# Kernel optimization log

Hardware: AMD Instinct MI355X
Metric: run time of the kernel (lower is better)

## Reference

```python
"""One layer of a bidirectional hybrid encoder trunk with parallel head groups.

Inputs:
  x    (BATCH, SEQ, D_MODEL)  residual stream
  mem  (BATCH, 256, D_MODEL)  fixed memory tokens
  per-layer parameters stacked on a leading DEPTH axis, plus a final RMSNorm gain.
Output:
  (BATCH, SEQ, D_MODEL)

Layer l:
  h = RMSNorm(x)
  [ret_q | ret_k | ret_v | ret_g | attn_q | attn_k | attn_v] = h @ W_in   (one combined projection)
  group A: bidirectional multi-scale retention (chunkwise recurrent, forward + backward scans,
           separate decays), per-head GroupNorm, swish gate
  group B: GQA with per-head RMS-normalised q/k, 2-D axial rotary, bidirectional,
           swept over 128-query blocks
  x = x + concat(A, B) @ W_out
  x = x + CrossAttn(RMSNorm(x), RMSNorm(mem))          (4 heads, 256 memory tokens)
  x = x + relu(RMSNorm(x) @ W_up)^2 @ W_down            (squared-ReLU MLP)
return RMSNorm(x)
"""
import jax, jax.numpy as jnp
from jax import lax

D_MODEL = 2048
BATCH = 2
SEQ = 8192
DEPTH = 1

HEAD_DIM = 128
MIX_WIDTH = D_MODEL
RET_WIDTH = MIX_WIDTH // 2
ATTN_WIDTH = MIX_WIDTH - RET_WIDTH
RET_HEADS = RET_WIDTH // HEAD_DIM
ATTN_HEADS = ATTN_WIDTH // HEAD_DIM
ATTN_KV_HEADS = ATTN_HEADS // 4
KV_WIDTH = ATTN_KV_HEADS * HEAD_DIM
IN_WIDTH = 4 * RET_WIDTH + ATTN_WIDTH + 2 * KV_WIDTH
RET_CHUNK = 128
Q_BLOCK = 128
GRID_W = 64
AXIS_DIM = HEAD_DIM // 2
ROPE_THETA = 10000.0
MEM_TOKENS = 256
CROSS_HEADS = 4
CROSS_HEAD_DIM = 128
CROSS_WIDTH = CROSS_HEADS * CROSS_HEAD_DIM
D_FF = 4 * D_MODEL
NORM_EPS = 1e-6


def rms_norm(x, w):
    xf = x.astype(jnp.float32)
    y = xf * lax.rsqrt(jnp.mean(xf * xf, axis=-1, keepdims=True) + NORM_EPS)
    return (y * w.astype(jnp.float32)).astype(x.dtype)


def axial_rope_tables(seq_len):
    """cos/sin tables (SEQ, AXIS_DIM//2) for row index t // GRID_W and column index t % GRID_W."""
    rows = seq_len // GRID_W
    row = jnp.repeat(jnp.arange(rows, dtype=jnp.float32), GRID_W)
    col = jnp.tile(jnp.arange(GRID_W, dtype=jnp.float32), rows)
    inv_freq = 1.0 / (ROPE_THETA ** (jnp.arange(0, AXIS_DIM, 2, dtype=jnp.float32) / AXIS_DIM))
    ang_r = row[:, None] * inv_freq[None, :]
    ang_c = col[:, None] * inv_freq[None, :]
    return (jnp.cos(ang_r), jnp.sin(ang_r), jnp.cos(ang_c), jnp.sin(ang_c))


def _rope_half(x, cos, sin):
    x1, x2 = jnp.split(x, 2, axis=-1)
    cos = cos.astype(x.dtype)
    sin = sin.astype(x.dtype)
    return jnp.concatenate([x1 * cos - x2 * sin, x2 * cos + x1 * sin], axis=-1)


def apply_axial_rope(x, rope):
    """x (..., S, HEAD_DIM): first half of dims rotated by row, second half by column."""
    cos_r, sin_r, cos_c, sin_c = rope
    xr, xc = jnp.split(x, 2, axis=-1)
    return jnp.concatenate([_rope_half(xr, cos_r, sin_r), _rope_half(xc, cos_c, sin_c)], axis=-1)


def retention_one_direction(q, k, v, log_gamma, strict):
    """Chunkwise-recurrent retention over increasing positions.
    q, k (B,H,S,dk), v (B,H,S,dv) float32; log_gamma (H,) float32 (negative).
    out_n = sum_{m<=n (or m<n if strict)} gamma^(n-m) (q_n . k_m) v_m
    """
    B, H, S, dk = q.shape
    dv = v.shape[-1]
    n_chunks = S // RET_CHUNK

    def to_chunks(t):
        return t.reshape(B, H, n_chunks, RET_CHUNK, t.shape[-1]).transpose(2, 0, 1, 3, 4)

    qc, kc, vc = to_chunks(q), to_chunks(k), to_chunks(v)
    idx = jnp.arange(RET_CHUNK, dtype=jnp.float32)
    rel = idx[:, None] - idx[None, :]
    mask = rel > 0 if strict else rel >= 0
    lg = log_gamma[:, None, None]
    decay_inner = jnp.where(mask[None], jnp.exp(lg * jnp.where(mask, rel, 0.0)[None]), 0.0)
    decay_query = jnp.exp(log_gamma[:, None] * (idx + 1.0)[None, :])[..., None]
    decay_key = jnp.exp(log_gamma[:, None] * (RET_CHUNK - 1.0 - idx)[None, :])[..., None]
    decay_chunk = jnp.exp(log_gamma * RET_CHUNK)[:, None, None]

    def step(state, inp):
        q_i, k_i, v_i = inp
        scores = jnp.einsum('bhnd,bhmd->bhnm', q_i, k_i) * decay_inner
        out = jnp.einsum('bhnm,bhmv->bhnv', scores, v_i)
        out = out + jnp.einsum('bhnd,bhdv->bhnv', q_i, state) * decay_query
        state = state * decay_chunk + jnp.einsum('bhmd,bhmv->bhdv', k_i * decay_key, v_i)
        return state, out

    state0 = jnp.zeros((B, H, dk, dv), jnp.float32)
    _, out = lax.scan(step, state0, (qc, kc, vc))
    return out.transpose(1, 2, 0, 3, 4).reshape(B, H, S, dv)


def bidirectional_retention(q, k, v, log_gamma_fwd, log_gamma_bwd):
    """Forward scan (includes the diagonal) + backward scan (strictly future), separate decays."""
    fwd = retention_one_direction(q, k, v, log_gamma_fwd, strict=False)
    flip = lambda t: jnp.flip(t, axis=2)
    bwd = flip(retention_one_direction(flip(q), flip(k), flip(v), log_gamma_bwd, strict=True))
    return fwd + bwd


def block_gqa_attention(q, k, v):
    """q (B,H,S,d), k/v (B,KVH,S,d); bidirectional softmax attention swept over query blocks.
    Returns (B, S, H*d)."""
    B, H, S, d = q.shape
    kvh = k.shape[1]
    groups = H // kvh
    n_blocks = S // Q_BLOCK
    scale = d ** -0.5
    qb = q.reshape(B, kvh, groups, n_blocks, Q_BLOCK, d).transpose(3, 0, 1, 2, 4, 5)

    def one_block(q_blk):
        s = jnp.einsum('bkgqd,bksd->bkgqs', q_blk, k).astype(jnp.float32) * scale
        p = jax.nn.softmax(s, axis=-1)
        return jnp.einsum('bkgqs,bksd->bkgqd', p.astype(v.dtype), v)

    o = lax.map(one_block, qb)
    return o.transpose(1, 0, 4, 2, 3, 5).reshape(B, S, H * d)


def hybrid_mixer(h, w_in, ret_decay_fwd, ret_decay_bwd, ret_gn_w, ret_gn_b,
                 attn_q_norm_w, attn_k_norm_w, w_out, rope):
    B, S, _ = h.shape
    proj = h @ w_in
    c1 = RET_WIDTH
    c2 = 2 * RET_WIDTH
    c3 = 3 * RET_WIDTH
    c4 = 4 * RET_WIDTH
    c5 = c4 + ATTN_WIDTH
    c6 = c5 + KV_WIDTH
    rq, rk, rv, rg, aq, ak, av = jnp.split(proj, [c1, c2, c3, c4, c5, c6], axis=-1)

    def heads(t, n):
        return t.reshape(B, S, n, HEAD_DIM).transpose(0, 2, 1, 3)

    rq = apply_axial_rope(heads(rq, RET_HEADS), rope).astype(jnp.float32)
    rk = (apply_axial_rope(heads(rk, RET_HEADS), rope).astype(jnp.float32)) * (HEAD_DIM ** -0.5)
    rv = heads(rv, RET_HEADS).astype(jnp.float32)
    log_g_f = -jnp.exp(ret_decay_fwd.astype(jnp.float32))
    log_g_b = -jnp.exp(ret_decay_bwd.astype(jnp.float32))
    y = bidirectional_retention(rq, rk, rv, log_g_f, log_g_b)
    mu = jnp.mean(y, axis=-1, keepdims=True)
    var = jnp.mean(jnp.square(y - mu), axis=-1, keepdims=True)
    y = ((y - mu) * lax.rsqrt(var + NORM_EPS)).transpose(0, 2, 1, 3).reshape(B, S, RET_WIDTH)
    y = y * ret_gn_w.astype(jnp.float32) + ret_gn_b.astype(jnp.float32)
    y_ret = (jax.nn.silu(rg.astype(jnp.float32)) * y).astype(h.dtype)

    aq = apply_axial_rope(rms_norm(heads(aq, ATTN_HEADS), attn_q_norm_w), rope)
    ak = apply_axial_rope(rms_norm(heads(ak, ATTN_KV_HEADS), attn_k_norm_w), rope)
    av = heads(av, ATTN_KV_HEADS)
    y_attn = block_gqa_attention(aq, ak, av)

    return jnp.concatenate([y_ret, y_attn], axis=-1) @ w_out


def memory_cross_attention(h, m, wq, wk, wv, wo):
    B, S, _ = h.shape
    M = m.shape[1]
    q = (h @ wq).reshape(B, S, CROSS_HEADS, CROSS_HEAD_DIM)
    k = (m @ wk).reshape(B, M, CROSS_HEADS, CROSS_HEAD_DIM)
    v = (m @ wv).reshape(B, M, CROSS_HEADS, CROSS_HEAD_DIM)
    s = jnp.einsum('bshd,bmhd->bhsm', q, k).astype(jnp.float32) * (CROSS_HEAD_DIM ** -0.5)
    p = jax.nn.softmax(s, axis=-1)
    o = jnp.einsum('bhsm,bmhd->bshd', p.astype(v.dtype), v).reshape(B, S, CROSS_WIDTH)
    return o @ wo


def setup_inputs(seed: int = 0) -> dict:
    key = jax.random.key(seed)
    ks = jax.random.split(key, 24)

    def w(k, shape, fan_in):
        return jax.random.normal(k, shape, jnp.float32) * (fan_in ** -0.5)

    def gain(k, shape):
        return 1.0 + 0.02 * jax.random.normal(k, shape, jnp.float32)

    base = jnp.log(-jnp.log1p(-(2.0 ** (-(5.0 + jnp.arange(RET_HEADS, dtype=jnp.float32))))))
    return {
        "x": jax.random.normal(ks[0], (BATCH, SEQ, D_MODEL), jnp.float32),
        "mem": jax.random.normal(ks[1], (BATCH, MEM_TOKENS, D_MODEL), jnp.float32),
        "norm_mix_w": gain(ks[2], (DEPTH, D_MODEL)),
        "w_in": w(ks[3], (DEPTH, D_MODEL, IN_WIDTH), D_MODEL),
        "ret_decay_fwd": base[None, :] + 0.05 * jax.random.normal(ks[4], (DEPTH, RET_HEADS), jnp.float32),
        "ret_decay_bwd": base[None, :] + 0.05 * jax.random.normal(ks[5], (DEPTH, RET_HEADS), jnp.float32),
        "ret_gn_w": gain(ks[6], (DEPTH, RET_WIDTH)),
        "ret_gn_b": 0.02 * jax.random.normal(ks[7], (DEPTH, RET_WIDTH), jnp.float32),
        "attn_q_norm_w": gain(ks[8], (DEPTH, HEAD_DIM)),
        "attn_k_norm_w": gain(ks[9], (DEPTH, HEAD_DIM)),
        "w_out": w(ks[10], (DEPTH, MIX_WIDTH, D_MODEL), MIX_WIDTH),
        "norm_cross_w": gain(ks[11], (DEPTH, D_MODEL)),
        "norm_mem_w": gain(ks[12], (DEPTH, D_MODEL)),
        "w_cross_q": w(ks[13], (DEPTH, D_MODEL, CROSS_WIDTH), D_MODEL),
        "w_cross_k": w(ks[14], (DEPTH, D_MODEL, CROSS_WIDTH), D_MODEL),
        "w_cross_v": w(ks[15], (DEPTH, D_MODEL, CROSS_WIDTH), D_MODEL),
        "w_cross_o": w(ks[16], (DEPTH, CROSS_WIDTH, D_MODEL), CROSS_WIDTH),
        "norm_mlp_w": gain(ks[17], (DEPTH, D_MODEL)),
        "w_mlp_up": w(ks[18], (DEPTH, D_MODEL, D_FF), D_MODEL),
        "w_mlp_down": w(ks[19], (DEPTH, D_FF, D_MODEL), D_FF),
        "norm_final_w": gain(ks[20], (D_MODEL,)),
    }


def reference(x, mem, norm_mix_w, w_in, ret_decay_fwd, ret_decay_bwd, ret_gn_w, ret_gn_b,
              attn_q_norm_w, attn_k_norm_w, w_out, norm_cross_w, norm_mem_w,
              w_cross_q, w_cross_k, w_cross_v, w_cross_o, norm_mlp_w,
              w_mlp_up, w_mlp_down, norm_final_w):
    rope = axial_rope_tables(x.shape[1])
    for l in range(DEPTH):
        h = rms_norm(x, norm_mix_w[l])
        x = x + hybrid_mixer(h, w_in[l], ret_decay_fwd[l], ret_decay_bwd[l], ret_gn_w[l], ret_gn_b[l],
                             attn_q_norm_w[l], attn_k_norm_w[l], w_out[l], rope)
        h = rms_norm(x, norm_cross_w[l])
        m = rms_norm(mem, norm_mem_w[l])
        x = x + memory_cross_attention(h, m, w_cross_q[l], w_cross_k[l], w_cross_v[l], w_cross_o[l])
        h = rms_norm(x, norm_mlp_w[l])
        x = x + jnp.square(jax.nn.relu(h @ w_mlp_up[l])) @ w_mlp_down[l]
    return rms_norm(x, norm_final_w)
```

## Files before the change

### kernel.hip

```cpp
#include <hip/hip_runtime.h>
#include <hip/hip_bf16.h>
#include <hip/hip_cooperative_groups.h>
#include <cstdio>
#include <cstdint>
namespace cg = cooperative_groups;
namespace pg8 {
#define PG8_LAS __attribute__((address_space(3)))
typedef unsigned short bf16_t;
typedef short bf16x8 __attribute__((ext_vector_type(8)));
typedef float f32x4 __attribute__((ext_vector_type(4)));
typedef unsigned u32x4 __attribute__((ext_vector_type(4)));
constexpr int BM = 256, BK = 64, HALF = 128, HTB = HALF * BK * 2  , STAGE_BYTES = 8 * HTB, NXCD = 8, WGM = 8;

__host__ __device__ __forceinline__ int lds_byte(int r, int c) { const int st = (r >> 4) * 2 + (c >> 5), rr = r & 15, cc = c & 31, ob = rr * 64 + cc * 2; return st * 1024 + (ob ^ (((ob >> 9) & 1) << 5)); }
__host__ __device__ __forceinline__ void stage_rc(int b, int& R, int& C) { const int st = b / 1024, sb = b % 1024, swz = sb ^ (((sb >> 9) & 1) << 5); R = (st >> 1) * 16 + swz / 64; C = (st & 1) * 32 + (swz % 64) / 2; }
__host__ __device__ __forceinline__ int perm32(int rho) { const int n = rho >> 4, i = rho & 15; return 8 * (i >> 2) + 4 * n + (i & 3); }

struct Unit { int pm, pn; };
struct Gemm { const bf16_t* A; const bf16_t* Bt; int M, N, K, lda; };

struct StaticOrder {
    int nM, nN, nwg, G, c;
    __host__ __device__ void init(int M, int N, int G_, int c_) { nM = M / BM; nN = N / BM; nwg = nM * nN; G = G_; c = c_; }
    __host__ __device__ bool next(int i, Unit& u) const {
// ... 244 lines not shown
  od = __builtin_amdgcn_mfma_f32_32x32x16_bf16(pa3, PK(l3, h3), od, 0, 0, 0);
#undef PK
}
__device__ __forceinline__ void pv_d0(f32x16* o, int vb, bf16x8 pa0, bf16x8 pa1, bf16x8 pa2, bf16x8 pa3) {
  pv_one<0>(o[0], vb, pa0, pa1, pa2, pa3); pv_one<1>(o[1], vb, pa0, pa1, pa2, pa3); pv_one<2>(o[2], vb, pa0, pa1, pa2, pa3); pv_one<3>(o[3], vb, pa0, pa1, pa2, pa3);
}

template <int LDQ, int LDK, int LDO, int VOFF>
__device__ __forceinline__ void attn_dense_body(const bf16* Qb, const bf16* __restrict__ Kh,
                                                bf16* Ob, int seq, char* lds) {
  using St = StageB; using SQ = StageB;
  const int tid = threadIdx.x, wid = tid >> 6, lane = tid & 63, r32 = lane & 31, hi = lane >> 5;
  bf16* V_lds = (bf16*)lds; bf16* K_lds = (bf16*)(lds + 2 * SHM_V);
  float* ws = (float*)(lds + 2 * SHM_V + 2 * SHM_K) + wid * 64; float* li_l = ws; float* al_l = ws + 32;
  float m_reg = -1e30f, l_reg = 0; f32x16 o[4] = {}; bf16x8 qr[8];
  const bf16* Qw = Qb + (long)(wid * QBLK + r32) * LDQ + hi * 8;
#pragma unroll
  for (int d0 = 0; d0 < 8; ++d0) qr[d0] = SQ::tobf(SQ::ld8(Qw + d0 * 16));
  const int sr = tid >> 4, sc = (tid & 15) * 8, vst0 = v_st(sr, sc), vst1 = v_st(32 + sr, sc);
  const int vb0 = (int)(uintptr_t)V_lds + v_rd_base(lane);
  struct { typename St::T vs0, vs1, ks0, ks1; } sr_[SDEPTH];
  const unsigned kvo0 = (unsigned)(sr * LDK + sc) * 2u, kvo1 = kvo0 + 32u * LDK * 2u;
#define SLOAD(i, k0) do { const char* kb_ = (const char*)Kh + (size_t)(k0) * (LDK * 2); \
    sr_[i].vs0 = *(const bf16x8*)(kb_ + kvo0 + VOFF * 2); sr_[i].vs1 = *(const bf16x8*)(kb_ + kvo1 + VOFF * 2); \
    sr_[i].ks0 = *(const bf16x8*)(kb_ + kvo0); sr_[i].ks1 = *(const bf16x8*)(kb_ + kvo1); } while (0)
#define SWRITE(b, i) do { *(bf16x8*)((char*)V_lds + (b) * SHM_V + vst0) = St::tobf(sr_[i].vs0);          \
    *(bf16x8*)((char*)V_lds + (b) * SHM_V + vst1) = St::tobf(sr_[i].vs1); int kc = sc * 2;               \
    *(bf16x8*)((char*)K_lds + (b) * SHM_K + KSWZ(sr, kc)) = St::tobf(sr_[i].ks0);                       \
    *(bf16x8*)((char*)K_lds + (b) * SHM_K + KSWZ(32 + sr, kc)) = St::tobf(sr_[i].ks1); } while (0)
#define SWAIT() do { if constexpr (SDEPTH == 2) asm volatile("s_waitcnt vmcnt(4)" ::: "memory"); else asm volatile("s_waitcnt vmcnt(0)" ::: "memory"); } while (0)
#define RESC(a) do { if (__any((a) < 1.f)) { if (hi == 0) al_l[r32] = (a); asm volatile("s_waitcnt lgkmcnt(0)" ::: "memory"); \
    for (int d = 0; d < 4; ++d) for (int r = 0; r < 16; ++r) o[d][r] *= al_l[crow(r, hi)]; } } while (0)
  f32x16 pA0, pA1, pB0, pB1; float mnA, mnB, alA, alB; bf16x8 pa0, pa1, pa2, pa3; const int NT = seq / KVBLK;
  constexpr int SE = 0, SO = SDEPTH - 1;
  SLOAD(SE, 0); asm volatile("s_waitcnt vmcnt(0)" ::: "memory"); SWRITE(0, SE); __syncthreads();
  qkt(pA0, pA1, K_lds, qr, r32, hi); partialSM(pA0, pA1, m_reg, mnA, alA);
  SLOAD(SO, KVBLK); if constexpr (SDEPTH == 2) { if (2 < NT) SLOAD(SE, 2 * KVBLK); }
  SWAIT(); SWRITE(1, SO); __syncthreads();
  for (int j = 1; j + 1 < NT; j += 2) {
    SBAR(); qkt(pB0, pB1, (bf16*)((char*)K_lds + SHM_K), qr, r32, hi);
    finishSM(pA0, pA1, alA, l_reg, pa0, pa1, pa2, pa3); SBAR();
    SLOAD(SO, (j + SDEPTH) * KVBLK); SBAR();
    pv_d0(o, vb0, pa0, pa1, pa2, pa3); partialSM(pB0, pB1, m_reg, mnB, alB);
    __syncthreads(); SWAIT(); SWRITE(0, SE);
    RESC(alB); __syncthreads();
    SBAR(); qkt(pA0, pA1, K_lds, qr, r32, hi);
    finishSM(pB0, pB1, alB, l_reg, pa0, pa1, pa2, pa3); SBAR();
    if (SDEPTH == 1 || j + 3 < NT) SLOAD(SE, (j + 1 + SDEPTH) * KVBLK); SBAR();
    pv_d0(o, vb0 + (int)SHM_V, pa0, pa1, pa2, pa3); partialSM(pA0, pA1, m_reg, mnA, alA);
    __syncthreads(); SWAIT(); SWRITE(1, SO);
    RESC(alA); __syncthreads();
  }
  SBAR(); qkt(pB0, pB1, (bf16*)((char*)K_lds + SHM_K), qr, r32, hi);
  finishSM(pA0, pA1, alA, l_reg, pa0, pa1, pa2, pa3); SBAR();
  pv_d0(o, vb0, pa0, pa1, pa2, pa3); partialSM(pB0, pB1, m_reg, mnB, alB);
  __syncthreads(); RESC(alB);
  finishSM(pB0, pB1, alB, l_reg, pa0, pa1, pa2, pa3); SBAR();
  pv_d0(o, vb0 + (int)SHM_V, pa0, pa1, pa2, pa3);
  if (hi == 0) li_l[r32] = l_reg; asm volatile("s_waitcnt lgkmcnt(0)" ::: "memory");
  float rli[16];
#pragma unroll
  for (int r = 0; r < 16; ++r) rli[r] = __builtin_amdgcn_rcpf(li_l[crow(r, hi)]);
  unsigned short* Ow = (unsigned short*)Ob + (long)(wid * QBLK) * LDO;
  int hi_o = hi, r32_o = r32; asm volatile("" : "+v"(hi_o), "+v"(r32_o));
  const unsigned lane_off = (unsigned)(4 * hi_o * LDO + r32_o);
#pragma unroll
  for (int r = 0; r < 16; ++r) {
#pragma unroll
    for (int d0 = 0; d0 < 4; ++d0) Ow[lane_off + (unsigned)(((r & 3) + 8 * (r >> 2)) * LDO + d0 * 32)] = (unsigned short)(cvtpk(o[d0][r] * rli[r], 0.f) & 0xffffu); }
#undef SLOAD
#undef SWRITE
#undef SWAIT
#undef RESC
}

}
constexpr int BATCH = 2, SEQ = 8192, DM = 2048, M = BATCH * SEQ, INW = 5632, DFF = 8192, CWID = 512, MEMT = 256, MROWS = BATCH * MEMT;
constexpr int C_RQ = 0, C_RK = 1024, C_RV = 2048, C_RG = 3072, C_AQ = 4096, C_AK = 5120, C_AV = 5376;
constexpr int NCH = 64;
constexpr float EPS = 1e-6f;
constexpr int NWAVES = 8;
constexpr size_t MiB = 1u << 20;
constexpr size_t WS_ROPE = 0;
constexpr size_t WS_SS1 = 1 * MiB, WS_SS2 = 3 * MiB, WS_SS3 = 5 * MiB;
constexpr size_t WS_KVC = 7 * MiB;
constexpr size_t WS_WIN = 8 * MiB, WS_WOUT = 30 * MiB, WS_WQ = 38 * MiB, WS_WKV = 40 * MiB, WS_WO = 44 * MiB, WS_WUP = 46 * MiB, WS_WDN = 78 * MiB;
constexpr size_t WS_XN = 110 * MiB;
constexpr size_t WS_MN = 174 * MiB;
constexpr size_t WS_PROJ = 176 * MiB;
constexpr size_t WS_VT = 352 * MiB;
constexpr size_t WS_ST = 384 * MiB;
constexpr size_t WS_QC = 448 * MiB;
constexpr size_t WS_U = 176 * MiB;
constexpr size_t WS_END = 464 * MiB;
static_assert(WS_U + (size_t)M * DFF * 2 <= WS_QC, "U overlay");
constexpr int LDS_BYTES = 147456;
constexpr int LDT = 136, TILE_B = 128 * LDT * 2;
constexpr int RED_OFF = 4 * TILE_B;
static_assert(RED_OFF + 4096 <= LDS_BYTES, "LDS map");

#define LAS __attribute__((address_space(3)))
typedef unsigned short bf16;
typedef unsigned v4u __attribute__((ext_vector_type(4)));
typedef unsigned v2u __attribute__((ext_vector_type(2)));
typedef float f32x4 __attribute__((ext_vector_type(4)));
typedef float f32x2 __attribute__((ext_vector_type(2)));
typedef short bf16x8 __attribute__((ext_vector_type(8)));
#define LDS_WAIT() asm volatile("s_waitcnt lgkmcnt(0)" ::: "memory")
__device__ __forceinline__ unsigned f2bf(float f) { unsigned u = __builtin_bit_cast(unsigned, f); return (u + 0x7fffu + ((u >> 16) & 1u)) >> 16; }
__device__ __forceinline__ unsigned pk2(float lo, float hi) { return f2bf(lo) | (f2bf(hi) << 16); }
__device__ __forceinline__ float bflo(unsigned w) { return __uint_as_float(w << 16); }
__device__ __forceinline__ float bfhi(unsigned w) { return __uint_as_float(w & 0xffff0000u); }
__device__ __forceinline__ float bf1(unsigned short h) { return __uint_as_float((unsigned)h << 16); }
__device__ __forceinline__ float wave_sum(float v) {
#pragma unroll
    for (int o = 1; o < 64; o <<= 1) v += __shfl_xor(v, o);
    return v;
}

struct Args { const float* in[21]; float* out; unsigned char* ws; int ph_lo, ph_hi, coop, pad; };

struct Frame {
    LAS unsigned char* lds; char* ldsg;
    int tid, lane, wave, vcu, G;
};

__device__ __forceinline__ void p0_transpose_item(const float* W, int K, int N, bf16* WT, int row_off, const float* gain, LAS float* scr, int item, int lane) {
    const int nblk = N / 32, kb = item / nblk, nb = item % nblk, k0 = 64 * kb, n0 = 32 * nb;
#pragma unroll
    for (int i = 0; i < 32; ++i) { const int kk = 2 * i + (lane >> 5); float w = W[(size_t)(k0 + kk) * N + n0 + (lane & 31)]; if (gain) w *= gain[k0 + kk]; scr[kk * 33 + (lane & 31)] = w; }
    LDS_WAIT(); asm volatile("" ::: "memory");
    const int c = lane & 7;
#pragma unroll
    for (int j = 0; j < 4; ++j) { const int n = (lane >> 3) + 8 * j; const LAS float* s = scr + (8 * c) * 33 + n;
        v4u o; o.x = pk2(s[0 * 33], s[1 * 33]); o.y = pk2(s[2 * 33], s[3 * 33]); o.z = pk2(s[4 * 33], s[5 * 33]); o.w = pk2(s[6 * 33], s[7 * 33]);
        *(v4u*)(WT + (size_t)(row_off + n0 + n) * K + k0 + 8 * c) = o; }
    LDS_WAIT(); asm volatile("" ::: "memory");
}
__device__ __forceinline__ void rms_row_to_bf16(const float* xrow, const float* w, bf16* orow, int lane) {
    const f32x4* xr = (const f32x4*)xrow + lane; const f32x4* wr = (const f32x4*)w + lane;
    f32x4 v[8]; float s = 0.f;
#pragma unroll
    for (int j = 0; j < 8; ++j) { v[j] = xr[64 * j]; s += (v[j].x * v[j].x + v[j].y * v[j].y) + (v[j].z * v[j].z + v[j].w * v[j].w); }
    const float rs = 1.0f / sqrtf(wave_sum(s) * (1.0f / 2048.0f) + EPS);
    v2u* o8 = (v2u*)orow + lane;
#pragma unroll
    for (int j = 0; j < 8; ++j) { const f32x4 g = wr[64 * j]; v2u o; o.x = pk2(v[j].x * rs * g.x, v[j].y * rs * g.y); o.y = pk2(v[j].z * rs * g.z, v[j].w * rs * g.w); o8[64 * j] = o; }
}

__device__ __forceinline__ void lds_mma128(f32x4 (&acc)[4][2], const LAS unsigned char* A, const LAS unsigned char* Bt, int wr, int wc, int fr, int fq) {
#pragma unroll
    for (int k0 = 0; k0 < 4; ++k0) {
        bf16x8 a[4], b[2];
#pragma unroll
        for (int m = 0; m < 4; ++m) a[m] = *(const LAS bf16x8*)(A + ((wr * 64 + m * 16 + fr) * LDT + k0 * 32 + fq * 8) * 2);
#pragma unroll
        for (int n = 0; n < 2; ++n) b[n] = *(const LAS bf16x8*)(Bt + ((wc * 32 + n * 16 + fr) * LDT + k0 * 32 + fq * 8) * 2);
#pragma unroll
        for (int m = 0; m < 4; ++m)
#pragma unroll
            for (int n = 0; n < 2; ++n) acc[m][n] = __builtin_amdgcn_mfma_f32_16x16x32_bf16(b[n], a[m], acc[m][n], 0, 0, 0);
    }
}
__device__ __forceinline__ void zero_acc(f32x4 (&acc)[4][2]) {
#pragma unroll
    for (int m = 0; m < 4; ++m)
#pragma unroll
        for (int n = 0; n < 2; ++n) acc[m][n] = (f32x4){0.f, 0.f, 0.f, 0.f};
}
__device__ __forceinline__ void tile_g2l(const bf16* g, size_t ld, LAS unsigned char* dst, int tid) {
    const int row = tid >> 2, seg = (tid & 3) * 32; const v4u* p = (const v4u*)(g + (size_t)row * ld + seg);
    v4u a = p[0], b = p[1], c = p[2], d = p[3];
    LAS v4u* q = (LAS v4u*)(dst + (row * LDT + seg) * 2);
    q[0] = a; q[1] = b; q[2] = c; q[3] = d;
}

__device__ __forceinline__ void ret_prep_task(const Frame& F, int task, bf16* PROJ, const f32x2* ROPE, bf16* VT, float* L, float lgf, float lgb) {
    int tid = F.tid; asm volatile("" : "+v"(tid));
    const int b = task >> 9, h = (task >> 6) & 7, c = task & 63;
    const int r = tid >> 2, q = tid & 3, half = q >> 1, sub = q & 1;
    const int t = c * 128 + r, pos = half ? (t & 63) : (t >> 6);
    const f32x4* rp = (const f32x4*)(ROPE + pos * 32 + sub * 16);
    const int d1 = half * 64 + sub * 16, d2 = d1 + 32;
    const size_t tok = (size_t)b * SEQ + t;
    LAS unsigned char* B0 = F.lds; LAS unsigned char* B1 = F.lds + TILE_B; LAS unsigned char* B2 = F.lds + 2 * TILE_B;
    f32x4 cs[8];
#pragma unroll
    for (int i = 0; i < 8; ++i) cs[i] = rp[i];
    {
        bf16* row = PROJ + tok * INW + C_RQ + h * 128;
        v4u a0 = *(const v4u*)(row + d1), a1 = *(const v4u*)(row + d1 + 8), b0 = *(const v4u*)(row + d2), b1 = *(const v4u*)(row + d2 + 8);
        v4u o1[2], o2[2];
#pragma unroll
        for (int i = 0; i < 8; ++i) {
            const unsigned wa = (i < 4) ? a0[i & 3] : a1[i & 3], wb = (i < 4) ? b0[i & 3] : b1[i & 3];
            const float x1l = bflo(wa), x1h = bfhi(wa), x2l = bflo(wb), x2h = bfhi(wb);
            const float cl = cs[i][0], sl = cs[i][1], ch = cs[i][2], sh = cs[i][3];
            const float y1l = x1l * cl - x2l * sl, y2l = x2l * cl + x1l * sl, y1h = x1h * ch - x2h * sh, y2h = x2h * ch + x1h * sh;
            o1[i >> 2][i & 3] = pk2(y1l, y1h); o2[i >> 2][i & 3] = pk2(y2l, y2h);
        }
        *(v4u*)(row + d1) = o1[0]; *(v4u*)(row + d1 + 8) = o1[1]; *(v4u*)(row + d2) = o2[0]; *(v4u*)(row + d2 + 8) = o2[1];
    }
    {
        bf16* row = PROJ + tok * INW + C_RK + h * 128;
        v4u a0 = *(const v4u*)(row + d1), a1 = *(const v4u*)(row + d1 + 8), b0 = *(const v4u*)(row + d2), b1 = *(const v4u*)(row + d2 + 8);
        const float wf = __expf(lgf * (float)(127 - r)), wb_ = __expf(lgb * (float)r);
        v4u o1[2], o2[2];
#pragma unroll
        for (int i = 0; i < 8; ++i) {
            const unsigned wa = (i < 4) ? a0[i & 3] : a1[i & 3], wb = (i < 4) ? b0[i & 3] : b1[i & 3];
            const float x1l = bflo(wa), x1h = bfhi(wa), x2l = bflo(wb), x2h = bfhi(wb);
            const float cl = cs[i][0], sl = cs[i][1], ch = cs[i][2], sh = cs[i][3];
            const float sc = 0.08838834764831845f;
            const float y1l = (x1l * cl - x2l * sl) * sc, y2l = (x2l * cl + x1l * sl) * sc, y1h = (x1h * ch - x2h * sh) * sc, y2h = (x2h * ch + x1h * sh) * sc;
            o1[i >> 2][i & 3] = pk2(y1l, y1h); o2[i >> 2][i & 3] = pk2(y2l, y2h);
            const int e = 2 * i;
            *(LAS unsigned short*)(B0 + ((d1 + e) * LDT + r) * 2) = (unsigned short)f2bf(y1l * wf);
            *(LAS unsigned short*)(B0 + ((d1 + e + 1) * LDT + r) * 2) = (unsigned short)f2bf(y1h * wf);
// ... 77 lines not shown
    LAS unsigned char* B0 = F.lds; LAS unsigned char* B1 = F.lds + TILE_B; LAS unsigned char* B2 = F.lds + 2 * TILE_B; LAS unsigned char* B3 = F.lds + 3 * TILE_B;
    LAS float* red1 = (LAS float*)(F.lds + RED_OFF); LAS float* red2 = red1 + 512;
    const size_t sf = ((size_t)(((b * 8 + h) * 2 + 0) * NCH + c)) * 16384, sb = ((size_t)(((b * 8 + h) * 2 + 1) * NCH + c)) * 16384;
    tile_g2l(PROJ + tok0 * INW + C_RQ + h * 128, INW, B0, tid);
    tile_g2l(PROJ + tok0 * INW + C_RK + h * 128, INW, B1, tid);
    tile_g2l(VT + (size_t)(b * 8 + h) * 128 * SEQ + c * 128, SEQ, B2, tid);
    tile_g2l(ST + sf, 128, B3, tid);
    __syncthreads();
    const int wid = __builtin_amdgcn_readfirstlane(tid >> 6), lane = tid & 63, wr = wid >> 2, wc = wid & 3, fr = lane & 15, fq = lane >> 4;
    f32x4 accS[4][2], accO[4][2];
    zero_acc(accS); zero_acc(accO);
    lds_mma128(accS, B0, B1, wr, wc, fr, fq);
    lds_mma128(accO, B0, B3, wr, wc, fr, fq);
    __syncthreads();
#pragma unroll
    for (int m = 0; m < 4; ++m) { const int nrow = wr * 64 + m * 16 + fr; const float df = __expf(lgf * (float)(nrow + 1));
#pragma unroll
        for (int n = 0; n < 2; ++n) { const int mc0 = wc * 32 + n * 16 + fq * 4; float p[4];
#pragma unroll
            for (int j = 0; j < 4; ++j) { const int d = nrow - (mc0 + j); const float dec = __expf((float)d * (d >= 0 ? lgf : -lgb)); p[j] = accS[m][n][j] * dec; }
            v2u w; w.x = pk2(p[0], p[1]); w.y = pk2(p[2], p[3]);
            *(LAS v2u*)(B1 + (nrow * LDT + mc0) * 2) = w;
            accO[m][n] = accO[m][n] * df; } }
    tile_g2l(ST + sb, 128, B3, tid);
    __syncthreads();
    lds_mma128(accO, B1, B2, wr, wc, fr, fq);
    zero_acc(accS);
    lds_mma128(accS, B0, B3, wr, wc, fr, fq);
    float mean[4], rstd[4];
#pragma unroll
    for (int m = 0; m < 4; ++m) { const int nrow = wr * 64 + m * 16 + fr; const float db = __expf(lgb * (float)(128 - nrow)); float s = 0.f;
#pragma unroll
        for (int n = 0; n < 2; ++n) { accO[m][n] = accO[m][n] + accS[m][n] * db; s += (accO[m][n][0] + accO[m][n][1]) + (accO[m][n][2] + accO[m][n][3]); }
        s += __shfl_xor(s, 16); s += __shfl_xor(s, 32);
        if (fq == 0) red1[nrow * 4 + wc] = s; }
    __syncthreads();
#pragma unroll
    for (int m = 0; m < 4; ++m) { const int nrow = wr * 64 + m * 16 + fr; const f32x4 pr = *(const LAS f32x4*)(red1 + nrow * 4);
        mean[m] = ((pr[0] + pr[1]) + (pr[2] + pr[3])) * (1.0f / 128.0f); float s = 0.f;
#pragma unroll
        for (int n = 0; n < 2; ++n) { const f32x4 d = accO[m][n] - mean[m]; s += (d[0] * d[0] + d[1] * d[1]) + (d[2] * d[2] + d[3] * d[3]); }
        s += __shfl_xor(s, 16); s += __shfl_xor(s, 32);
        if (fq == 0) red2[nrow * 4 + wc] = s; }
    __syncthreads();
#pragma unroll
    for (int m = 0; m < 4; ++m) { const int nrow = wr * 64 + m * 16 + fr; const f32x4 pr = *(const LAS f32x4*)(red2 + nrow * 4);
        rstd[m] = 1.0f / sqrtf(((pr[0] + pr[1]) + (pr[2] + pr[3])) * (1.0f / 128.0f) + EPS);
        bf16* grow = PROJ + (tok0 + nrow) * INW + C_RG + h * 128;
#pragma unroll
        for (int n = 0; n < 2; ++n) { const int col = wc * 32 + n * 16 + fq * 4;
            const f32x4 gw = *(const f32x4*)(gnw + h * 128 + col), gb = *(const f32x4*)(gnb + h * 128 + col);
            const v2u gv = *(const v2u*)(grow + col);
            const float g0 = bflo(gv.x), g1 = bfhi(gv.x), g2 = bflo(gv.y), g3 = bfhi(gv.y);
            const f32x4 y = (accO[m][n] - mean[m]) * rstd[m] * gw + gb;
            const float o0 = y[0] * g0 / (1.0f + __expf(-g0)), o1 = y[1] * g1 / (1.0f + __expf(-g1)), o2 = y[2] * g2 / (1.0f + __expf(-g2)), o3 = y[3] * g3 / (1.0f + __expf(-g3));
            v2u w; w.x = pk2(o0, o1); w.y = pk2(o2, o3); *(v2u*)(grow + col) = w; } }
    __syncthreads();
}

__global__ void __launch_bounds__(NWAVES * 64, 2) mega_fwd(Args args) {
    extern __shared__ __attribute__((aligned(16))) unsigned char lds[];
    cg::grid_group grid = cg::this_grid();
    Frame F;
    F.lds = (LAS unsigned char*)lds; F.ldsg = (char*)lds;
    F.tid = threadIdx.x; F.lane = F.tid & 63; F.wave = __builtin_amdgcn_readfirstlane(F.tid >> 6);
    F.G = gridDim.x; { const int bx = blockIdx.x; F.vcu = (F.G % 8 == 0) ? (bx % 8) * (F.G / 8) + bx / 8 : bx; }
    unsigned char* ws = args.ws;
    const float* x = args.in[0]; const float* mem = args.in[1]; const float* norm_mix_w = args.in[2]; const float* w_in = args.in[3];
    const float* dec_f = args.in[4]; const float* dec_b = args.in[5]; const float* gnw = args.in[6]; const float* gnb = args.in[7];
    const float* qnw = args.in[8]; const float* knw = args.in[9]; const float* w_out = args.in[10]; const float* norm_cross_w = args.in[11];
    const float* norm_mem_w = args.in[12]; const float* wcq = args.in[13]; const float* wck = args.in[14]; const float* wcv = args.in[15];
    const float* wco = args.in[16]; const float* norm_mlp_w = args.in[17]; const float* w_up = args.in[18]; const float* w_dn = args.in[19];
    const float* norm_final_w = args.in[20];
    float* out = args.out;
    f32x2* ROPE = (f32x2*)(ws + WS_ROPE);
    float* SS1 = (float*)(ws + WS_SS1); float* SS2 = (float*)(ws + WS_SS2); float* SS3 = (float*)(ws + WS_SS3);
    bf16* KVC = (bf16*)(ws + WS_KVC);
    bf16* WIN = (bf16*)(ws + WS_WIN); bf16* WOUT = (bf16*)(ws + WS_WOUT); bf16* WQ = (bf16*)(ws + WS_WQ); bf16* WKV = (bf16*)(ws + WS_WKV);
    bf16* WO = (bf16*)(ws + WS_WO); bf16* WUP = (bf16*)(ws + WS_WUP); bf16* WDN = (bf16*)(ws + WS_WDN);
    bf16* XN = (bf16*)(ws + WS_XN); bf16* MN = (bf16*)(ws + WS_MN); bf16* PROJ = (bf16*)(ws + WS_PROJ); bf16* VT = (bf16*)(ws + WS_VT);
    bf16* ST = (bf16*)(ws + WS_ST); bf16* QC = (bf16*)(ws + WS_QC); bf16* U = (bf16*)(ws + WS_U);
    float* L = out;
    const int lo = args.ph_lo, hi = args.ph_hi;
#ifndef PH_MASK
#define PH_MASK 0xfff
#endif
#define IN(k) ((((PH_MASK) >> (k)) & 1) && lo <= (k) && (k) < hi)
#define SEAM(k) do { if (IN(k) && IN((k) + 1)) { if (args.coop) grid.sync(); } } while (0)
    const int gw = F.vcu * NWAVES + F.wave, NGW = F.G * NWAVES;
    const int bid = blockIdx.x, G = F.G;

    if (IN(0)) {
        LAS float* scr = (LAS float*)(F.lds + F.wave * 16384);
        constexpr int I_IN = (DM / 64) * (INW / 32), I_OUT = (DM / 64) * (DM / 32), I_C = (DM / 64) * (CWID / 32), I_CO = (CWID / 64) * (DM / 32),
                      I_UP = (DM / 64) * (DFF / 32), I_DN = (DFF / 64) * (DM / 32);
        constexpr int NITEMS = I_IN + I_OUT + 3 * I_C + I_CO + I_UP + I_DN;
        for (int it = gw; it < NITEMS; it += NGW) {
            int r = it;
            if (r < I_IN) { p0_transpose_item(w_in, DM, INW, WIN, 0, nullptr, scr, r, F.lane); continue; } r -= I_IN;
            if (r < I_OUT) { p0_transpose_item(w_out, DM, DM, WOUT, 0, nullptr, scr, r, F.lane); continue; } r -= I_OUT;
            if (r < I_C) { p0_transpose_item(wcq, DM, CWID, WQ, 0, norm_cross_w, scr, r, F.lane); continue; } r -= I_C;
            if (r < I_C) { p0_transpose_item(wck, DM, CWID, WKV, 0, nullptr, scr, r, F.lane); continue; } r -= I_C;
            if (r < I_C) { p0_transpose_item(wcv, DM, CWID, WKV, CWID, nullptr, scr, r, F.lane); continue; } r -= I_C;
            if (r < I_CO) { p0_transpose_item(wco, CWID, DM, WO, 0, nullptr, scr, r, F.lane); continue; } r -= I_CO;
            if (r < I_UP) { p0_transpose_item(w_up, DM, DFF, WUP, 0, norm_mlp_w, scr, r, F.lane); continue; } r -= I_UP;
            p0_transpose_item(w_dn, DFF, DM, WDN, 0, nullptr, scr, r, F.lane);
        }
        for (int m = gw; m < M + MROWS; m += NGW) {
            if (m < M) rms_row_to_bf16(x + (size_t)m * DM, norm_mix_w, XN + (size_t)m * DM, F.lane);
            else rms_row_to_bf16(mem + (size_t)(m - M) * DM, norm_mem_w, MN + (size_t)(m - M) * DM, F.lane);
        }
        for (int e = bid * 512 + F.tid; e < 128 * 32; e += G * 512) {
            const int pos = e >> 5, i = e & 31;
            double f = 1.0; for (int k = 0; k < i; ++k) f *= 0.7498942093324559;
            const float invf = (float)f; const float angf = (float)pos * invf; const double a = (double)angf;
            const double kk = __builtin_rint(a * 0.15915494309189535); const double r = a - kk * 6.283185307179586477;
            const double r2 = r * r; double tc = 1.0, cc = 1.0, ts = r, sn = r;
            for (int n = 1; n <= 16; ++n) { tc *= -r2 / (double)((2 * n - 1) * (2 * n)); cc += tc; ts *= -r2 / (double)((2 * n) * (2 * n + 1)); sn += ts; }
            ROPE[e] = (f32x2){(float)cc, (float)sn};
        }
    }
    SEAM(0);

    if (IN(1)) {
        { pg8::Gemm g{XN, WIN, M, INW, DM, DM}; pg8::StaticOrder S; S.init(M, INW, G, bid);
          pg8::EpiBf<0> E{PROJ, INW, nullptr};
          pg8::gemm_phase<pg8::EpiBf<0>, pg8::StaticOrder, true, true>(F.lds, g, S, E); }
        { pg8::Gemm g{MN, WKV, MROWS, 2 * CWID, DM, DM}; pg8::StaticOrder S; S.init(MROWS, 2 * CWID, G, (bid + G / 2) % G);
          pg8::EpiBf<0> E{KVC, 2 * CWID, nullptr};
          pg8::gemm_phase<pg8::EpiBf<0>, pg8::StaticOrder, true, true>(F.lds, g, S, E); }
    }
    SEAM(1);

    if (IN(2)) {
        for (int task = bid; task < BATCH * 8 * NCH; task += G) {
            const int h = (task >> 6) & 7;
            const float lgf = -expf(dec_f[h]), lgb = -expf(dec_b[h]);
            ret_prep_task(F, task, PROJ, ROPE, VT, L, lgf, lgb);
        }
        for (int task = bid; task < (M / 128) * 10; task += G) qknorm_task(F, task, PROJ, ROPE, qnw, knw);
    }
    SEAM(2);

    if (IN(3)) {
        for (int e = bid * 512 + F.tid; e < 32 * 4096; e += G * 512) {
            const int series = e >> 12, off4 = e & 4095, dir = series & 1, h = (series >> 1) & 7;
            const float lg = -expf(dir ? dec_b[h] : dec_f[h]); const float g128 = expf(lg * 128.0f);
            const f32x4* Lp = (const f32x4*)(L + (size_t)series * NCH * 16384) + off4; v2u* Sp = (v2u*)(ST + (size_t)series * NCH * 16384) + off4;
            f32x4 s = (f32x4){0.f, 0.f, 0.f, 0.f};
            if (dir == 0) {
#pragma unroll 8
                for (int c = 0; c < NCH; ++c) { v2u w; w.x = pk2(s[0], s[1]); w.y = pk2(s[2], s[3]); Sp[(size_t)c * 4096] = w; const f32x4 l = Lp[(size_t)c * 4096]; s = s * g128 + l; }
            } else {
#pragma unroll 8
                for (int c = NCH - 1; c >= 0; --c) { v2u w; w.x = pk2(s[0], s[1]); w.y = pk2(s[2], s[3]); Sp[(size_t)c * 4096] = w; const f32x4 l = Lp[(size_t)c * 4096]; s = s * g128 + l; }
            }
        }
    }
    SEAM(3);

    if (IN(4)) {
#ifndef SKIP_ATT
        for (int u = bid; u < 512; u += G) {
            const int bk = u >> 7, b = bk >> 1, kvh = bk & 1, g = (u >> 5) & 3, qb = u & 31, h = kvh * 4 + g;
            bf16* Qb = PROJ + ((size_t)b * SEQ + (size_t)qb * 256) * INW + C_AQ + h * 128;
            const bf16* Kh = PROJ + (size_t)b * SEQ * INW + C_AK + kvh * 128;
            att::attn_dense_body<INW, INW, INW, C_AV - C_AK>((const att::bf16*)Qb, (const att::bf16*)Kh, (att::bf16*)Qb, SEQ, F.ldsg);
            __syncthreads();
        }
#endif
#ifndef SKIP_RET
        for (int task = bid; task < BATCH * 8 * NCH; task += G) {
            const int h = (task >> 6) & 7;
            const float lgf = -expf(dec_f[h]), lgb = -expf(dec_b[h]);
            ret_out_task(F, task, PROJ, VT, ST, gnw, gnb, lgf, lgb);
        }
#endif
    }
    SEAM(4);

    if (IN(5)) {
        pg8::Gemm g{PROJ + C_RG, WOUT, M, DM, DM, INW}; pg8::StaticOrder S; S.init(M, DM, G, bid);
        pg8::EpiResid E{x, out, XN, SS1};
        pg8::gemm_phase<pg8::EpiResid, pg8::StaticOrder, true, true>(F.lds, g, S, E);
    }
    SEAM(5);

    if (IN(6)) {
        pg8::Gemm g{XN, WQ, M, CWID, DM, DM}; pg8::StaticOrder S; S.init(M, CWID, G, bid);
        pg8::EpiBf<1> E{QC, CWID, SS1};
        pg8::gemm_phase<pg8::EpiBf<1>, pg8::StaticOrder, true, true>(F.lds, g, S, E);
    }
    SEAM(6);

    if (IN(7)) {
        for (int u = bid; u < BATCH * 4 * 32; u += G) {
            const int b = u >> 7, h = (u >> 5) & 3, qb = u & 31;
            bf16* Qb = QC + ((size_t)b * SEQ + (size_t)qb * 256) * CWID + h * 128;
            const bf16* Kh = KVC + (size_t)b * MEMT * (2 * CWID) + h * 128;
            att::attn_dense_body<CWID, 2 * CWID, CWID, CWID>((const att::bf16*)Qb, (const att::bf16*)Kh, (att::bf16*)Qb, MEMT, F.ldsg);
            __syncthreads();
        }
    }
    SEAM(7);

    if (IN(8)) {
        pg8::Gemm g{QC, WO, M, DM, CWID, CWID}; pg8::StaticOrder S; S.init(M, DM, G, bid);
        pg8::EpiResid E{out, out, XN, SS2};
        pg8::gemm_phase<pg8::EpiResid, pg8::StaticOrder, true, true>(F.lds, g, S, E);
    }
    SEAM(8);

    if (IN(9)) {
        pg8::Gemm g{XN, WUP, M, DFF, DM, DM}; pg8::StaticOrder S; S.init(M, DFF, G, bid);
        pg8::EpiBf<2> E{U, DFF, SS2};
        pg8::gemm_phase<pg8::EpiBf<2>, pg8::StaticOrder, true, true>(F.lds, g, S, E);
#ifdef PROBE_P9X2
        __syncthreads(); pg8::gemm_phase<pg8::EpiBf<2>, pg8::StaticOrder, true, true>(F.lds, g, S, E);
#endif
    }
    SEAM(9);

    if (IN(10)) {
        pg8::Gemm g{U, WDN, M, DM, DFF, DFF}; pg8::StaticOrder S; S.init(M, DM, G, bid);
        pg8::EpiResid E{out, out, nullptr, SS3};
        pg8::gemm_phase<pg8::EpiResid, pg8::StaticOrder, true, true>(F.lds, g, S, E);
    }
    SEAM(10);

    if (IN(11)) {
        for (int m = gw; m < M; m += NGW) {
            const float p = (F.lane < 32) ? SS3[(size_t)m * 32 + F.lane] : 0.f;
            const float rs = 1.0f / sqrtf(wave_sum(p) * (1.0f / 2048.0f) + EPS);
            f32x4* xr = (f32x4*)(out + (size_t)m * DM) + F.lane; const f32x4* wr = (const f32x4*)norm_final_w + F.lane;
#pragma unroll
            for (int j = 0; j < 8; ++j) { const f32x4 v = xr[64 * j], g = wr[64 * j]; xr[64 * j] = v * rs * g; }
        }
    }
#undef IN
#undef SEAM
}

#ifndef MK_PER_PHASE
#define MK_PER_PHASE 0
#endif
constexpr int NPHASE = 12;
extern "C" void kernel_launch(void* const* d_in, const int* in_sizes, int n_in, void* d_out, int out_size, void* d_ws, size_t ws_size, hipStream_t stream) {
    static int grid = 0;
    if (grid == 0) {
        if (n_in != 21 || in_sizes[0] != M * DM || out_size != M * DM || ws_size < WS_END) {
            fprintf(stderr, "kernel_launch: unexpected shapes: n_in %d in0 %d out %d ws %zu (need >= %zu); nothing launched\n", n_in, n_in > 0 ? in_sizes[0] : -1, out_size, ws_size, (size_t)WS_END);
            grid = -1; return; }
        int dev = 0, cus = 0, per_cu = 0;
        if (hipGetDevice(&dev) != hipSuccess || hipDeviceGetAttribute(&cus, hipDeviceAttributeMultiprocessorCount, dev) != hipSuccess) { grid = -1; return; }
        if (hipFuncSetAttribute((const void*)mega_fwd, hipFuncAttributeMaxDynamicSharedMemorySize, LDS_BYTES) != hipSuccess) { fprintf(stderr, "kernel_launch: hipFuncSetAttribute failed\n"); grid = -1; return; }
        if (hipOccupancyMaxActiveBlocksPerMultiprocessor(&per_cu, (const void*)mega_fwd, NWAVES * 64, LDS_BYTES) != hipSuccess || per_cu < 1) {
            fprintf(stderr, "kernel_launch: occupancy query says %d blocks per CU\n", per_cu); per_cu = 1; }
        (void)hipGetLastError();
        grid = cus;
    }
    if (grid < 0) return;
    Args a{};
    for (int i = 0; i < 21; ++i) a.in[i] = (const float*)d_in[i];
    a.out = (float*)d_out; a.ws = (unsigned char*)d_ws;
#if MK_PER_PHASE
    for (int p = 0; p < NPHASE; ++p) { a.ph_lo = p; a.ph_hi = p + 1; a.coop = 0; hipLaunchKernelGGL(mega_fwd, dim3(grid), dim3(NWAVES * 64), LDS_BYTES, stream, a); }
#else
    a.ph_lo = 0; a.ph_hi = NPHASE; a.coop = 1;
    void* kargs[] = {&a};
    const hipError_t e = hipLaunchCooperativeKernel((const void*)mega_fwd, dim3(grid), dim3(NWAVES * 64), kargs, LDS_BYTES, stream);
    if (e != hipSuccess) fprintf(stderr, "kernel_launch: cooperative launch failed: %s (grid %d)\n", hipGetErrorString(e), grid);
#endif
}
```

Before: 2.866 ms.

## Replace grid.sync with hierarchical per-XCD barrier, widen transpose tiles, batch scan loads

Replaces the cooperative-groups grid.sync at each phase seam with a custom two-level barrier. Blocks first meet on per-XCD counters, then a single leader per XCD meets at a top-level counter, with a spin timeout as a safety valve. The control words are zeroed by a memset before launch. The weight transpose now handles 64x64 tiles with float4 loads, and the chunk-state scan loads 8 chunks up front before the serial recurrence, to improve memory-level parallelism. This adds risk from the hand-written atomics, the timeout escape that could silently break synchronisation, and the larger LDS scratch per wave.

```diff
diff --git a/kernel.hip b/kernel.hip
--- a/kernel.hip
+++ b/kernel.hip
@@ -350,6 +350,7 @@
 constexpr int NWAVES = 8;
 constexpr size_t MiB = 1u << 20;
 constexpr size_t WS_ROPE = 0;
+constexpr size_t WS_CTL = 512 * 1024, CTL_ZERO_BYTES = 16384;
 constexpr size_t WS_SS1 = 1 * MiB, WS_SS2 = 3 * MiB, WS_SS3 = 5 * MiB;
 constexpr size_t WS_KVC = 7 * MiB;
 constexpr size_t WS_WIN = 8 * MiB, WS_WOUT = 30 * MiB, WS_WQ = 38 * MiB, WS_WKV = 40 * MiB, WS_WO = 44 * MiB, WS_WUP = 46 * MiB, WS_WDN = 78 * MiB;
@@ -365,7 +366,8 @@
 constexpr int LDS_BYTES = 147456;
 constexpr int LDT = 136, TILE_B = 128 * LDT * 2;
 constexpr int RED_OFF = 4 * TILE_B;
-static_assert(RED_OFF + 4096 <= LDS_BYTES, "LDS map");
+constexpr int MISC_OFF = LDS_BYTES - 64;
+static_assert(MISC_OFF + 16 <= LDS_BYTES && RED_OFF + 4096 <= MISC_OFF && 7 * 18432 + 64 * 65 * 4 <= MISC_OFF, "LDS map");
 
 #define LAS __attribute__((address_space(3)))
 typedef unsigned short bf16;
@@ -386,6 +388,74 @@
     return v;
 }
 
+#define XB_TMO      128
+#define XB_XCNT(j)  (256  + 64 * (j))
+#define XB_XSUB(j)  (1280 + 64 * (j))
+#define XB_XGEN(j)  (2304 + 64 * (j))
+#define XB_TOP      3328
+#define XB_TOPGEN   3392
+#define XCD_BAR_WORDS 3456
+#define XB_SPIN_CAP (1u << 18)
+
+__device__ __forceinline__ unsigned xb_ld(unsigned* p)              { return __hip_atomic_load(p, __ATOMIC_RELAXED, __HIP_MEMORY_SCOPE_AGENT); }
+__device__ __forceinline__ unsigned xb_add(unsigned* p, unsigned v) { return __hip_atomic_fetch_add(p, v, __ATOMIC_RELAXED, __HIP_MEMORY_SCOPE_AGENT); }
+__device__ __forceinline__ unsigned xb_xcc_id() { return (unsigned)__builtin_amdgcn_s_getreg((3 << 11) | 20) & 0xFu; }
+#define XB_SPIN(cond, bar) do { unsigned _sp = 0; while (cond) { __builtin_amdgcn_s_sleep(1); \
+    if ((++_sp & 255u) == 0u) { if (xb_ld(&(bar)[XB_TMO])) break; if (_sp > XB_SPIN_CAP) { atomicAdd(&(bar)[XB_TMO], 1u); break; } } } } while (0)
+
+struct XcdBarrier {
+    unsigned* bar; unsigned x;
+    volatile LAS unsigned* st;
+};
+
+__device__ __forceinline__ XcdBarrier xcd_barrier_post(unsigned* bar, volatile LAS unsigned* st) {
+    XcdBarrier b; b.bar = bar; b.x = xb_xcc_id(); b.st = st;
+    if (threadIdx.x == 0) (void)xb_add(&bar[XB_XCNT(b.x)], 1u);
+    return b;
+}
+__device__ __forceinline__ void xcd_barrier_complete(unsigned* bar, unsigned x, unsigned& nloc, unsigned& nx) {
+    const unsigned G = gridDim.x * gridDim.y * gridDim.z;
+    unsigned sum, cnt, mine, sp = 0u;
+    for (;;) {
+        sum = 0u; cnt = 0u; mine = 0u;
+#pragma unroll
+        for (unsigned j = 0; j < 16; ++j) { const unsigned c = xb_ld(&bar[XB_XCNT(j)]); sum += c; cnt += (c > 0u) ? 1u : 0u; mine = (j == x) ? c : mine; }
+        if (sum == G) break;
+        __builtin_amdgcn_s_sleep(1);
+        if ((++sp & 255u) == 0u) { if (xb_ld(&bar[XB_TMO])) break; if (sp > XB_SPIN_CAP) { atomicAdd(&bar[XB_TMO], 1u); break; } }
+    }
+    nloc = mine > 0u ? mine : 1u; nx = cnt > 0u ? cnt : 1u;
+}
+
+__device__ __forceinline__ void xcd_barrier(const XcdBarrier& b) {
+    asm volatile("s_waitcnt vmcnt(0)" ::: "memory");
+    __syncthreads();
+    if (threadIdx.x == 0) {
+        unsigned* bar = b.bar;
+        __builtin_amdgcn_s_waitcnt(0);
+        unsigned nloc = b.st[0], nx = b.st[1];
+        if (nloc == 0u) { xcd_barrier_complete(bar, b.x, nloc, nx); b.st[0] = nloc; b.st[1] = nx; }
+        const unsigned old = xb_add(&bar[XB_XSUB(b.x)], 1u);
+        const unsigned gen = old / nloc;
+        if (old + 1u == (gen + 1u) * nloc) {
+            __builtin_amdgcn_fence(__ATOMIC_RELEASE, "agent");
+            asm volatile("s_waitcnt vmcnt(0)" ::: "memory");
+            const unsigned og = xb_add(&bar[XB_TOP], 1u);
+            const unsigned tg = og / nx;
+            if (og + 1u == (tg + 1u) * nx) xb_add(&bar[XB_TOPGEN], 1u);
+            else XB_SPIN(xb_ld(&bar[XB_TOPGEN]) == tg, bar);
+            __builtin_amdgcn_fence(__ATOMIC_ACQUIRE, "agent");
+            xb_add(&bar[XB_XGEN(b.x)], 1u);
+            asm volatile("s_waitcnt vmcnt(0)" ::: "memory");
+        } else {
+            XB_SPIN(xb_ld(&bar[XB_XGEN(b.x)]) == gen, bar);
+            __builtin_amdgcn_fence(__ATOMIC_ACQUIRE, "agent");
+            asm volatile("s_waitcnt vmcnt(0)" ::: "memory");
+        }
+    }
+    __syncthreads();
+}
+
 struct Args { const float* in[21]; float* out; unsigned char* ws; int ph_lo, ph_hi, coop, pad; };
 
 struct Frame {
@@ -394,14 +464,21 @@
 };
 
 __device__ __forceinline__ void p0_transpose_item(const float* W, int K, int N, bf16* WT, int row_off, const float* gain, LAS float* scr, int item, int lane) {
-    const int nblk = N / 32, kb = item / nblk, nb = item % nblk, k0 = 64 * kb, n0 = 32 * nb;
-#pragma unroll
-    for (int i = 0; i < 32; ++i) { const int kk = 2 * i + (lane >> 5); float w = W[(size_t)(k0 + kk) * N + n0 + (lane & 31)]; if (gain) w *= gain[k0 + kk]; scr[kk * 33 + (lane & 31)] = w; }
+    const int nblk = N / 64, kb = item / nblk, nb = item - kb * nblk, k0 = 64 * kb, n0 = 64 * nb;
+    const int r4 = lane >> 4, c4 = (lane & 15) * 4;
+    f32x4 v[16];
+#pragma unroll
+    for (int i = 0; i < 16; ++i) v[i] = *(const f32x4*)(W + (size_t)(k0 + 4 * i + r4) * N + n0 + c4);
+    if (gain) {
+#pragma unroll
+        for (int i = 0; i < 16; ++i) v[i] = v[i] * gain[k0 + 4 * i + r4]; }
+#pragma unroll
+    for (int i = 0; i < 16; ++i) { LAS float* d = scr + (4 * i + r4) * 65 + c4; d[0] = v[i][0]; d[1] = v[i][1]; d[2] = v[i][2]; d[3] = v[i][3]; }
     LDS_WAIT(); asm volatile("" ::: "memory");
-    const int c = lane & 7;
-#pragma unroll
-    for (int j = 0; j < 4; ++j) { const int n = (lane >> 3) + 8 * j; const LAS float* s = scr + (8 * c) * 33 + n;
-        v4u o; o.x = pk2(s[0 * 33], s[1 * 33]); o.y = pk2(s[2 * 33], s[3 * 33]); o.z = pk2(s[4 * 33], s[5 * 33]); o.w = pk2(s[6 * 33], s[7 * 33]);
+    const int c = lane & 7, nl = lane >> 3;
+#pragma unroll
+    for (int j = 0; j < 8; ++j) { const int n = nl + 8 * j; const LAS float* s = scr + (8 * c) * 65 + n;
+        v4u o; o.x = pk2(s[0 * 65], s[1 * 65]); o.y = pk2(s[2 * 65], s[3 * 65]); o.z = pk2(s[4 * 65], s[5 * 65]); o.w = pk2(s[6 * 65], s[7 * 65]);
         *(v4u*)(WT + (size_t)(row_off + n0 + n) * K + k0 + 8 * c) = o; }
     LDS_WAIT(); asm volatile("" ::: "memory");
 }
@@ -645,18 +722,30 @@
     bf16* ST = (bf16*)(ws + WS_ST); bf16* QC = (bf16*)(ws + WS_QC); bf16* U = (bf16*)(ws + WS_U);
     float* L = out;
     const int lo = args.ph_lo, hi = args.ph_hi;
+    volatile LAS unsigned* misc = (volatile LAS unsigned*)(F.lds + MISC_OFF);
+    if (F.tid < 4) misc[F.tid] = 0u;
+    __syncthreads();
+    XcdBarrier xbar; xbar.bar = (unsigned*)(ws + WS_CTL); xbar.x = 0; xbar.st = nullptr;
+    if (args.coop == 1) xbar = xcd_barrier_post((unsigned*)(ws + WS_CTL), misc);
 #ifndef PH_MASK
 #define PH_MASK 0xfff
 #endif
 #define IN(k) ((((PH_MASK) >> (k)) & 1) && lo <= (k) && (k) < hi)
-#define SEAM(k) do { if (IN(k) && IN((k) + 1)) { if (args.coop) grid.sync(); } } while (0)
+#ifndef REPS
+#define REPS 1
+#endif
+#define SEAM(k) do { if (IN(k) && IN((k) + 1)) { if (args.coop == 1) { for (int rs_ = 0; rs_ < REPS; ++rs_) xcd_barrier(xbar); } else if (args.coop == 2) grid.sync(); } } while (0)
     const int gw = F.vcu * NWAVES + F.wave, NGW = F.G * NWAVES;
     const int bid = blockIdx.x, G = F.G;
 
-    if (IN(0)) {
-        LAS float* scr = (LAS float*)(F.lds + F.wave * 16384);
-        constexpr int I_IN = (DM / 64) * (INW / 32), I_OUT = (DM / 64) * (DM / 32), I_C = (DM / 64) * (CWID / 32), I_CO = (CWID / 64) * (DM / 32),
-                      I_UP = (DM / 64) * (DFF / 32), I_DN = (DFF / 64) * (DM / 32);
+#ifndef REP0
+#define REP0 1
+#endif
+    if (IN(0)) for (int rep_ = 0; rep_ < REP0; ++rep_) {
+        __syncthreads();
+        LAS float* scr = (LAS float*)(F.lds + F.wave * 18432);
+        constexpr int I_IN = (DM / 64) * (INW / 64), I_OUT = (DM / 64) * (DM / 64), I_C = (DM / 64) * (CWID / 64), I_CO = (CWID / 64) * (DM / 64),
+                      I_UP = (DM / 64) * (DFF / 64), I_DN = (DFF / 64) * (DM / 64);
         constexpr int NITEMS = I_IN + I_OUT + 3 * I_C + I_CO + I_UP + I_DN;
         for (int it = gw; it < NITEMS; it += NGW) {
             int r = it;
@@ -705,18 +794,27 @@
     }
     SEAM(2);
 
-    if (IN(3)) {
+#ifndef REP3
+#define REP3 1
+#endif
+    if (IN(3)) for (int rep_ = 0; rep_ < REP3; ++rep_) {
         for (int e = bid * 512 + F.tid; e < 32 * 4096; e += G * 512) {
             const int series = e >> 12, off4 = e & 4095, dir = series & 1, h = (series >> 1) & 7;
             const float lg = -expf(dir ? dec_b[h] : dec_f[h]); const float g128 = expf(lg * 128.0f);
             const f32x4* Lp = (const f32x4*)(L + (size_t)series * NCH * 16384) + off4; v2u* Sp = (v2u*)(ST + (size_t)series * NCH * 16384) + off4;
             f32x4 s = (f32x4){0.f, 0.f, 0.f, 0.f};
             if (dir == 0) {
-#pragma unroll 8
-                for (int c = 0; c < NCH; ++c) { v2u w; w.x = pk2(s[0], s[1]); w.y = pk2(s[2], s[3]); Sp[(size_t)c * 4096] = w; const f32x4 l = Lp[(size_t)c * 4096]; s = s * g128 + l; }
+                for (int c0 = 0; c0 < NCH; c0 += 8) { f32x4 l[8];
+#pragma unroll
+                    for (int i = 0; i < 8; ++i) l[i] = Lp[(size_t)(c0 + i) * 4096];
+#pragma unroll
+                    for (int i = 0; i < 8; ++i) { v2u w; w.x = pk2(s[0], s[1]); w.y = pk2(s[2], s[3]); Sp[(size_t)(c0 + i) * 4096] = w; s = s * g128 + l[i]; } }
             } else {
-#pragma unroll 8
-                for (int c = NCH - 1; c >= 0; --c) { v2u w; w.x = pk2(s[0], s[1]); w.y = pk2(s[2], s[3]); Sp[(size_t)c * 4096] = w; const f32x4 l = Lp[(size_t)c * 4096]; s = s * g128 + l; }
+                for (int c0 = NCH - 8; c0 >= 0; c0 -= 8) { f32x4 l[8];
+#pragma unroll
+                    for (int i = 0; i < 8; ++i) l[i] = Lp[(size_t)(c0 + i) * 4096];
+#pragma unroll
+                    for (int i = 7; i >= 0; --i) { v2u w; w.x = pk2(s[0], s[1]); w.y = pk2(s[2], s[3]); Sp[(size_t)(c0 + i) * 4096] = w; s = s * g128 + l[i]; } }
             }
         }
     }
@@ -829,6 +927,7 @@
 #if MK_PER_PHASE
     for (int p = 0; p < NPHASE; ++p) { a.ph_lo = p; a.ph_hi = p + 1; a.coop = 0; hipLaunchKernelGGL(mega_fwd, dim3(grid), dim3(NWAVES * 64), LDS_BYTES, stream, a); }
 #else
+    if (hipMemsetAsync((char*)d_ws + WS_CTL, 0, CTL_ZERO_BYTES, stream) != hipSuccess) { fprintf(stderr, "kernel_launch: memset failed\n"); return; }
     a.ph_lo = 0; a.ph_hi = NPHASE; a.coop = 1;
     void* kargs[] = {&a};
     const hipError_t e = hipLaunchCooperativeKernel((const void*)mega_fwd, dim3(grid), dim3(NWAVES * 64), kargs, LDS_BYTES, stream);
```

Measured after the change: 2.534 ms (median of 2 runs). 11.6% less time.
